# Performance work log

Measured on AMD Instinct MI355X. Metric: run time of the kernel, lower is better.

The kernel has to match this reference:

```python
"""Hybrid bidirectional encoder layer (parallel head groups, Hymba-style) applied to two request groups with shared weights.

Inputs:
  x_prompt (BATCH, SEQ, D_MODEL), x_sample (DEC_BATCH, DEC_SEQ, D_MODEL)
  c_prompt (BATCH, D_MODEL), c_sample (DEC_BATCH, D_MODEL)  per-sequence conditioning vectors
  weights stacked over DEPTH layers.
Outputs: (y_prompt (BATCH, SEQ, D_MODEL), y_sample (DEC_BATCH, DEC_SEQ, D_MODEL)).

Per layer: adaLN(c) -> shift/scale/gate; h = RMSNorm_pre(x)*(1+scale)+shift; one combined input
projection split into [pool | q | k | v | gate]; branch A = multi-scale centred mean pooling minus token,
per-group linear, per-channel scale; branch B = bidirectional retention (forward + backward chunkwise
scans with separate learned multi-scale decays, rotary q/k, per-head group norm); concat * SiLU(gate);
one output projection; RMSNorm_post; x + gate * post.
"""
import jax, jax.numpy as jnp
from jax import lax
import numpy as np

D_MODEL = 1024
BATCH = 8
SEQ = 8192
DEPTH = 1
DEC_BATCH = 8
DEC_SEQ = 4096

D_MIX = 2 * D_MODEL
D_POOL = D_MIX // 2
D_RET = D_MIX - D_POOL
POOL_WINDOWS = (2, 4, 8, 16)
N_POOL_GROUPS = len(POOL_WINDOWS)
POOL_GROUP = D_POOL // N_POOL_GROUPS
N_RET_HEADS = 8
RET_HEAD_DIM = D_RET // N_RET_HEADS
CHUNK = 128
ROPE_BASE = 10000.0
NORM_EPS = 1e-6
D_IN = D_POOL + 3 * D_RET + D_MIX


def rms_norm(x, g):
    xf = x.astype(jnp.float32)
    y = xf * lax.rsqrt(jnp.mean(xf * xf, axis=-1, keepdims=True) + NORM_EPS)
    return (y * g.astype(jnp.float32)).astype(x.dtype)


def multiscale_pool(u, w_grp, scale):
    """u: (B, S, D_POOL) -> (B, S, D_POOL) float32. Centred mean over [t-w/2, t+w/2) minus token."""
    B, S, _ = u.shape
    uf = u.astype(jnp.float32).reshape(B, S, N_POOL_GROUPS, POOL_GROUP)
    cs = jnp.concatenate([jnp.zeros((B, 1, N_POOL_GROUPS, POOL_GROUP), jnp.float32),
                          jnp.cumsum(uf, axis=1)], axis=1)
    t = np.arange(S)
    outs = []
    for g, w in enumerate(POOL_WINDOWS):
        lo = np.clip(t - w // 2, 0, S)
        hi = np.clip(t + w // 2, 0, S)
        csg = cs[:, :, g]
        win_sum = jnp.take(csg, hi, axis=1) - jnp.take(csg, lo, axis=1)
        mean = win_sum / jnp.asarray(hi - lo, jnp.float32)[None, :, None]
        outs.append(mean - uf[:, :, g])
    p = jnp.stack(outs, axis=2)
    p = jnp.einsum('bsgc,gcd->bsgd', p, w_grp.astype(jnp.float32)).reshape(B, S, D_POOL)
    return p * scale.astype(jnp.float32)


def rope(x, pos):
    """x: (B, H, S, d) float32, pos: (S,) float32."""
    half = x.shape[-1] // 2
    freqs = ROPE_BASE ** (-jnp.arange(half, dtype=jnp.float32) / half)
    ang = pos[:, None] * freqs[None, :]
    cos, sin = jnp.cos(ang), jnp.sin(ang)
    x1, x2 = x[..., :half], x[..., half:]
    return jnp.concatenate([x1 * cos - x2 * sin, x2 * cos + x1 * sin], axis=-1)


def log_decay(a):
    """gamma = 1 - 2^-a per head; returns log gamma (float32)."""
    return jnp.log1p(-jnp.exp2(-a.astype(jnp.float32)))


def chunk_retention(q, k, v, log_gamma, strict):
    """Chunkwise-recurrent retention o_t = sum_{s<=t (or s<t)} gamma^{t-s} (q_t.k_s) v_s.
    q, k, v: (B, H, S, d) float32; log_gamma: (H,)."""
    B, H, S, d = q.shape
    n = S // CHUNK
    to_chunks = lambda t: jnp.moveaxis(t.reshape(B, H, n, CHUNK, d), 2, 0)
    idx = jnp.arange(CHUNK, dtype=jnp.float32)
    diff = idx[:, None] - idx[None, :]
    mask = diff > 0 if strict else diff >= 0
    lg = log_gamma[:, None, None]
    D = jnp.where(mask[None], jnp.exp(jnp.where(mask, diff, 0.0)[None] * lg), 0.0)
    q_decay = jnp.exp((idx + 1.0)[None, :] * log_gamma[:, None])[..., None]
    k_decay = jnp.exp((CHUNK - 1.0 - idx)[None, :] * log_gamma[:, None])[..., None]
    chunk_decay = jnp.exp(CHUNK * log_gamma)[:, None, None]

    def step(state, inp):
        qc, kc, vc = inp
        inner = jnp.einsum('bhid,bhjd->bhij', qc, kc) * D
        o = (jnp.einsum('bhij,bhjv->bhiv', inner, vc)
             + jnp.einsum('bhid,bhdv->bhiv', qc * q_decay, state))
        state = state * chunk_decay + jnp.einsum('bhjd,bhjv->bhdv', kc * k_decay, vc)
        return state, o

    state0 = jnp.zeros((B, H, d, d), jnp.float32)
    _, o = lax.scan(step, state0, (to_chunks(q), to_chunks(k), to_chunks(v)))
    return jnp.moveaxis(o, 0, 2).reshape(B, H, S, d)


def bidir_retention(q, k, v, dec_f, dec_b):
    """q, k, v: (B, S, D_RET) -> (B, S, D_RET) float32."""
    B, S, _ = q.shape
    heads = lambda t: t.reshape(B, S, N_RET_HEADS, RET_HEAD_DIM).transpose(0, 2, 1, 3).astype(jnp.float32)
    pos = jnp.arange(S, dtype=jnp.float32)
    qh = rope(heads(q), pos)
    kh = rope(heads(k), pos) * (RET_HEAD_DIM ** -0.5)
    vh = heads(v)
    rev = lambda t: jnp.flip(t, axis=2)
    o_f = chunk_retention(qh, kh, vh, log_decay(dec_f), strict=False)
    o_b = rev(chunk_retention(rev(qh), rev(kh), rev(vh), log_decay(dec_b), strict=True))
    o = o_f + o_b
    mu = jnp.mean(o, axis=-1, keepdims=True)
    var = jnp.mean(jnp.square(o - mu), axis=-1, keepdims=True)
    o = (o - mu) * lax.rsqrt(var + NORM_EPS)
    return o.transpose(0, 2, 1, 3).reshape(B, S, D_RET)


def encoder_layer(x, c, ada_w, ada_b, g_pre, g_post, w_in, pool_w, pool_scale, dec_f, dec_b, w_out):
    mod = jnp.einsum('bd,de->be', jax.nn.silu(c), ada_w) + ada_b
    shift, scale, gate = jnp.split(mod, 3, axis=-1)
    h = rms_norm(x, g_pre) * (1.0 + scale[:, None, :]) + shift[:, None, :]
    proj = jnp.einsum('bsd,de->bse', h, w_in)
    u_pool, q, k, v, z = jnp.split(
        proj, [D_POOL, D_POOL + D_RET, D_POOL + 2 * D_RET, D_POOL + 3 * D_RET], axis=-1)
    y_pool = multiscale_pool(u_pool, pool_w, pool_scale)
    y_ret = bidir_retention(q, k, v, dec_f, dec_b)
    y = jnp.concatenate([y_pool, y_ret], axis=-1) * jax.nn.silu(z.astype(jnp.float32))
    out = jnp.einsum('bse,ed->bsd', y.astype(x.dtype), w_out)
    return x + gate[:, None, :] * rms_norm(out, g_post)


def setup_inputs(seed: int = 0) -> dict:
    key = jax.random.key(seed)
    ks = jax.random.split(key, 16)
    f32 = jnp.float32
    nrm = lambda k, shape, s: jax.random.normal(k, shape, f32) * s
    base_decay = 5.0 + jnp.arange(N_RET_HEADS, dtype=f32)
    return {
        "x_prompt": nrm(ks[0], (BATCH, SEQ, D_MODEL), 1.0),
        "x_sample": nrm(ks[1], (DEC_BATCH, DEC_SEQ, D_MODEL), 1.0),
        "c_prompt": nrm(ks[2], (BATCH, D_MODEL), 1.0),
        "c_sample": nrm(ks[3], (DEC_BATCH, D_MODEL), 1.0),
        "ada_w": nrm(ks[4], (DEPTH, D_MODEL, 3 * D_MODEL), D_MODEL ** -0.5),
        "ada_b": nrm(ks[5], (DEPTH, 3 * D_MODEL), 0.02),
        "norm_pre": 1.0 + nrm(ks[6], (DEPTH, D_MODEL), 0.02),
        "norm_post": 1.0 + nrm(ks[7], (DEPTH, D_MODEL), 0.02),
        "w_in": nrm(ks[8], (DEPTH, D_MODEL, D_IN), D_MODEL ** -0.5),
        "pool_w": nrm(ks[9], (DEPTH, N_POOL_GROUPS, POOL_GROUP, POOL_GROUP), POOL_GROUP ** -0.5),
        "pool_scale": 1.0 + nrm(ks[10], (DEPTH, D_POOL), 0.02),
        "ret_decay_fwd": base_decay[None, :] + nrm(ks[11], (DEPTH, N_RET_HEADS), 0.1),
        "ret_decay_bwd": base_decay[None, :] + nrm(ks[12], (DEPTH, N_RET_HEADS), 0.1),
        "w_out": nrm(ks[13], (DEPTH, D_MIX, D_MODEL), D_MIX ** -0.5),
    }


def reference(x_prompt, x_sample, c_prompt, c_sample, ada_w, ada_b, norm_pre, norm_post,
              w_in, pool_w, pool_scale, ret_decay_fwd, ret_decay_bwd, w_out):
    y_prompt = x_prompt
    y_sample = x_sample
    for l in range(DEPTH):
        params = (ada_w[l], ada_b[l], norm_pre[l], norm_post[l], w_in[l], pool_w[l],
                  pool_scale[l], ret_decay_fwd[l], ret_decay_bwd[l], w_out[l])
        y_prompt = encoder_layer(y_prompt, c_prompt, *params)
        y_sample = encoder_layer(y_sample, c_sample, *params)
    return (y_prompt, y_sample)
```

## Files before the change

### kernel.hip

```cpp
#include <hip/hip_runtime.h>
#include <hip/hip_cooperative_groups.h>
#include <cstdio>
#include <cstdint>
namespace cg = cooperative_groups;

#define LAS __attribute__((address_space(3)))
typedef unsigned short bf16_t;
typedef short bf16x8 __attribute__((ext_vector_type(8)));
typedef float f32x4 __attribute__((ext_vector_type(4)));
typedef unsigned u32x4 __attribute__((ext_vector_type(4)));
typedef unsigned u32x2 __attribute__((ext_vector_type(2)));

constexpr int NTHR = 512, NWAVES = 8;
constexpr int DM = 1024, DIN = 6144, DMIX = 2048;
constexpr int T_P = 65536, T_S = 32768, T_ALL = 98304, S_P = 8192, S_S = 4096;
constexpr float EPS = 1e-6f;
constexpr size_t MiB = 1u << 20;
constexpr size_t WS_MOD = 0;
constexpr size_t WS_WIN = 1 * MiB;
constexpr size_t WS_WOUT = 13 * MiB;
constexpr size_t WS_PART = 17 * MiB;
constexpr size_t WS_H = 24 * MiB;
constexpr size_t WS_U = 216 * MiB;
constexpr size_t WS_Q = 408 * MiB;
constexpr size_t WS_K = 600 * MiB;
constexpr size_t WS_VT = 792 * MiB;
constexpr size_t WS_END = 984 * MiB;
constexpr int LDS_BYTES = 147456;

__device__ __forceinline__ unsigned pk_bf16(float lo, float hi) { unsigned r; asm("v_cvt_pk_bf16_f32 %0, %1, %2" : "=v"(r) : "v"(lo), "v"(hi)); return r; }
__device__ __forceinline__ float bf_lo(unsigned u) { return __uint_as_float(u << 16); }
__device__ __forceinline__ float bf_hi(unsigned u) { return __uint_as_float(u & 0xffff0000u); }
__device__ __forceinline__ float wave_sum(float v) {
#pragma unroll
    for (int o = 1; o < 64; o <<= 1) v += __shfl_xor(v, o);
    return v;
}
__device__ __forceinline__ float silu_f(float z) { return z * __builtin_amdgcn_rcpf(1.0f + __builtin_amdgcn_exp2f(-1.4426950408889634f * z)); }
__device__ __forceinline__ void row_info(int m, int& b16, int& pos) { if (m < T_P) { b16 = m >> 13; pos = m & 8191; } else { const int mm = m - T_P; b16 = 8 + (mm >> 12); pos = mm & 4095; } }

namespace pg8 {
constexpr int BM = 256, BK = 64, HALF = 128, HTB = HALF * BK * 2, STAGE_BYTES = 8 * HTB, NXCD = 8, WGM = 8;
__host__ __device__ __forceinline__ int lds_byte(int r, int c) { const int st = (r >> 4) * 2 + (c >> 5), rr = r & 15, cc = c & 31, ob = rr * 64 + cc * 2; return st * 1024 + (ob ^ (((ob >> 9) & 1) << 5)); }
__host__ __device__ __forceinline__ void stage_rc(int b, int& R, int& C) { const int st = b / 1024, sb = b % 1024, swz = sb ^ (((sb >> 9) & 1) << 5); R = (st >> 1) * 16 + swz / 64; C = (st & 1) * 32 + (swz % 64) / 2; }
__host__ __device__ __forceinline__ int perm32(int rho) { const int n = rho >> 4, i = rho & 15; return 8 * (i >> 2) + 4 * n + (i & 3); }

struct Unit { const char* a; const char* b; int pm, pn; };

__device__ __forceinline__ bool order_next(int i, int G, int c, int nM, int nN, int& pm, int& pn) {
    const int nwg = nM * nN; const long L = (long)i * G + c; if (L >= nwg) return false;
    int wgid = (int)L; { const int q = nwg / NXCD, r = nwg % NXCD, xcd = wgid % NXCD, off = wgid / NXCD; wgid = (xcd < r ? xcd * (q + 1) : r * (q + 1) + (xcd - r) * q) + off; }
    const int nig = WGM * nN, gid = wgid / nig, fm = gid * WGM, gsz = (nM - fm) < WGM ? (nM - fm) : WGM;
    pm = fm + ((wgid % nig) % gsz); pn = (wgid % nig) / gsz; return true;
}

template <class Epi, class Sched>
__device__ __forceinline__ void gemm_phase(LAS unsigned char* lds, const int K, const Sched& S, const Epi& E) {
    const int tid = threadIdx.x, wid = __builtin_amdgcn_readfirstlane(tid >> 6), lane = tid & 63, wr = wid >> 2, wc = wid & 3, fr = lane & 15, fq = lane >> 4;
    const int nt = K / BK;
    unsigned voffA[2], voffB[2];
#pragma unroll
    for (int i = 0; i < 2; ++i) { int R, C; stage_rc(tid * 16 + i * 8192, R, C); const int Rb = (R & ~31) + perm32(R & 31);
        voffA[i] = (unsigned)(R * K + C) * 2u; voffB[i] = (unsigned)(Rb * K + C) * 2u; }
    const size_t kstep = (size_t)(BK * 2);
    const size_t hstep = (size_t)HALF * K * 2;
    const unsigned ldsw = (unsigned)wid * 1024u;
    const int aoff = lds_byte(wr * 64 + fr, fq * 8), boff = lds_byte(wc * 32 + fr, fq * 8);
#define PG8_SA(b, h) (((b) * 2 + (h)) * HTB)
#define PG8_SB(b, h) ((4 + (b) * 2 + (h)) * HTB)
#define PG8_STAGE(bufoff, gbase, voff) do { _Pragma("unroll") for (int _i = 0; _i < 2; ++_i) \
        __builtin_amdgcn_global_load_lds((const unsigned*)((const char*)(gbase) + (voff)[_i]), (LAS unsigned*)(lds + (bufoff) + ldsw + _i * 8192), 16, 0, 0); } while (0)
#define PG8_LDA(dst, b, h) do { _Pragma("unroll") for (int m = 0; m < 4; ++m) _Pragma("unroll") for (int k = 0; k < 2; ++k) dst[m][k] = *(const LAS bf16x8*)(lds + PG8_SA(b, h) + aoff + m * 2048 + k * 1024); } while (0)
#define PG8_LDB(dst, b, h) do { _Pragma("unroll") for (int n = 0; n < 2; ++n) _Pragma("unroll") for (int k = 0; k < 2; ++k) dst[n][k] = *(const LAS bf16x8*)(lds + PG8_SB(b, h) + boff + n * 2048 + k * 1024); } while (0)
#define PG8_MMA(ai, bj, At, Bt) do { __builtin_amdgcn_s_setprio(1); _Pragma("unroll") for (int m = 0; m < 4; ++m) _Pragma("unroll") for (int n = 0; n < 2; ++n) _Pragma("unroll") for (int k = 0; k < 2; ++k) \
        acc[ai][bj][m][n] = __builtin_amdgcn_mfma_f32_16x16x32_bf16(Bt[n][k], At[m][k], acc[ai][bj][m][n], 0, 0, 0); __builtin_amdgcn_s_setprio(0); } while (0)
#define PG8_WAIT_V(n) asm volatile("s_waitcnt vmcnt(" #n ")" ::: "memory")
#define PG8_WAIT_L(n) asm volatile("s_waitcnt lgkmcnt(" #n ")" ::: "memory")
#define PG8_BAR __builtin_amdgcn_s_barrier()
#define PG8_SCHED __builtin_amdgcn_sched_barrier(0)
    Unit cur, nxt; int ui = 0;
    if (!S.next(0, cur)) return;
    f32x4 acc[2][2][4][2];
#pragma unroll
    for (int a = 0; a < 2; ++a)
#pragma unroll
        for (int b = 0; b < 2; ++b)
#pragma unroll
            for (int m = 0; m < 4; ++m)
#pragma unroll
                for (int n = 0; n < 2; ++n) acc[a][b][m][n] = (f32x4){0.f, 0.f, 0.f, 0.f};
    bf16x8 At[4][2], B0[2][2], B1[2][2];
    const char* cA = cur.a; const char* cB = cur.b;
    PG8_STAGE(PG8_SB(0, 0), cB, voffB); PG8_STAGE(PG8_SB(0, 1), cB + hstep, voffB); PG8_STAGE(PG8_SA(0, 0), cA, voffA); PG8_STAGE(PG8_SA(0, 1), cA + hstep, voffA);
    if (wr == 1) PG8_BAR;
    PG8_WAIT_V(2); PG8_BAR;
    PG8_STAGE(PG8_SB(1, 0), cB + kstep, voffB); PG8_STAGE(PG8_SA(1, 0), cA + kstep, voffA); PG8_STAGE(PG8_SB(1, 1), cB + hstep + kstep, voffB);
    PG8_WAIT_V(6); PG8_BAR;
    for (;;) {
        const bool has_next = S.next(ui + 1, nxt);
        const char* nA = has_next ? nxt.a : cA; const char* nB = has_next ? nxt.b : cB;
        for (int t = 0; t < nt; t += 2) {
            const bool last = (t == nt - 2);
            const char* a1 = cA + (size_t)(t + 1) * kstep;
            const char* a2 = last ? nA : cA + (size_t)(t + 2) * kstep; const char* b2 = last ? nB : cB + (size_t)(t + 2) * kstep;
            const char* a3 = a2 + kstep; const char* b3 = b2 + kstep;
            PG8_LDB(B0, 0, 0); PG8_LDB(B1, 0, 1); PG8_SCHED; PG8_LDA(At, 0, 0); PG8_STAGE(PG8_SA(1, 1), a1 + hstep, voffA);
            PG8_WAIT_V(8); PG8_WAIT_L(0); PG8_BAR; PG8_MMA(0, 0, At, B0); PG8_MMA(0, 1, At, B1); PG8_BAR; PG8_SCHED;
            PG8_LDA(At, 0, 1); PG8_STAGE(PG8_SB(0, 0), b2, voffB); PG8_STAGE(PG8_SB(0, 1), b2 + hstep, voffB); PG8_STAGE(PG8_SA(0, 0), a2, voffA);
            PG8_WAIT_V(8); PG8_WAIT_L(0); PG8_BAR; PG8_MMA(1, 0, At, B0); PG8_MMA(1, 1, At, B1); PG8_BAR; PG8_SCHED;
            PG8_LDB(B0, 1, 0); PG8_LDB(B1, 1, 1); PG8_SCHED; PG8_LDA(At, 1, 0); PG8_STAGE(PG8_SA(0, 1), a2 + hstep, voffA);
            PG8_WAIT_V(8); PG8_WAIT_L(0); PG8_BAR; PG8_MMA(0, 0, At, B0); PG8_MMA(0, 1, At, B1); PG8_BAR; PG8_SCHED;
            PG8_LDA(At, 1, 1); PG8_STAGE(PG8_SB(1, 0), b3, voffB); PG8_STAGE(PG8_SB(1, 1), b3 + hstep, voffB); PG8_STAGE(PG8_SA(1, 0), a3, voffA);
            PG8_WAIT_V(8); PG8_WAIT_L(0); PG8_BAR; PG8_MMA(1, 0, At, B0); PG8_MMA(1, 1, At, B1); PG8_BAR; PG8_SCHED;
        }
        if (wr == 0) PG8_BAR;
        E(acc, cur, wr, wc, fr, fq);
        if (!has_next) break;
#pragma unroll
        for (int a = 0; a < 2; ++a)
#pragma unroll
            for (int b = 0; b < 2; ++b)
#pragma unroll
                for (int m = 0; m < 4; ++m)
#pragma unroll
                    for (int n = 0; n < 2; ++n) acc[a][b][m][n] = (f32x4){0.f, 0.f, 0.f, 0.f};
        cur = nxt; cA = nA; cB = nB; ++ui;
        if (wr == 1) PG8_BAR;
    }
    PG8_WAIT_V(0);
    PG8_BAR;
#undef PG8_SA
#undef PG8_SB
#undef PG8_STAGE
#undef PG8_LDA
#undef PG8_LDB
#undef PG8_MMA
#undef PG8_WAIT_V
#undef PG8_WAIT_L
#undef PG8_BAR
#undef PG8_SCHED
}
}

struct Args { const float* in[14]; float* out; unsigned char* ws; int ph_lo, ph_hi; };

struct Ctx {
    const float *xp, *xs, *cp, *cs, *ada_w, *ada_b, *g_pre, *g_post, *w_in, *pool_w, *pool_scale, *dec_f, *dec_b, *w_out;
    float* out; unsigned char* ws;
    float* mod; bf16_t *WinT, *WoutT; float* part; bf16_t *H, *U, *Q, *Kb, *VT, *Z, *KV, *OUTB;
    int tid, lane, wave, G, bid;
};
__device__ __forceinline__ const float* x_row(const Ctx& F, int m) { return m < T_P ? F.xp + (size_t)m * DM : F.xs + (size_t)(m - T_P) * DM; }

__device__ __forceinline__ int colmap(int rho) {
    const int pn = rho >> 8;
    if (pn < 4 || pn >= 12) return rho;
    const int s = rho & 255, bj = s >> 7, sp = s & 127;
    return 1024 * (pn >> 2) + (2 * (pn & 3) + (sp >> 6)) * 128 + 64 * bj + (sp & 63);
}
__device__ __forceinline__ void p0_write_tile(bf16_t* WT, int Kdst, int row0, int k0, LAS float* scr, int lane) {
    asm volatile("s_waitcnt lgkmcnt(0)" ::: "memory");
    const int c = lane & 7;
#pragma unroll
    for (int j = 0; j < 4; ++j) { const int n = (lane >> 3) + 8 * j; const LAS float* s = scr + (8 * c) * 33 + n;
        u32x4 o; o.x = pk_bf16(s[0 * 33], s[1 * 33]); o.y = pk_bf16(s[2 * 33], s[3 * 33]); o.z = pk_bf16(s[4 * 33], s[5 * 33]); o.w = pk_bf16(s[6 * 33], s[7 * 33]);
        *(u32x4*)(WT + (size_t)(row0 + n) * Kdst + k0 + 8 * c) = o; }
    asm volatile("s_waitcnt lgkmcnt(0)" ::: "memory");
}
__device__ __forceinline__ void p0_transpose_item(const float* W, int N, int k0, int n0src, bf16_t* WT, int Kdst, int row0, LAS float* scr, int lane) {
#pragma unroll 8
    for (int i = 0; i < 32; ++i) { const int kk = 2 * i + (lane >> 5); scr[kk * 33 + (lane & 31)] = W[(size_t)(k0 + kk) * N + n0src + (lane & 31)]; }
    p0_write_tile(WT, Kdst, row0, k0, scr, lane);
}
__device__ __forceinline__ void p0_fold_item(const Ctx& F, int item, LAS float* scr, int lane) {
    const int kb = item >> 5, nb = item & 31, k0 = 64 * kb, rho0 = 32 * nb, g = rho0 >> 8, d0 = rho0 & 255;
    const int kl = lane >> 3, dg = lane & 7;
    f32x4 acc[8];
#pragma unroll
    for (int q = 0; q < 8; ++q) acc[q] = (f32x4){0.f, 0.f, 0.f, 0.f};
    const float* pw0 = F.pool_w + (size_t)g * 65536 + d0 + 4 * dg;
    const float* wi0 = F.w_in + (size_t)(k0 + kl) * DIN + g * 256;
#pragma unroll 4
    for (int c = 0; c < 256; c += 4) {
        f32x4 pw[4];
#pragma unroll
        for (int cc = 0; cc < 4; ++cc) pw[cc] = *(const f32x4*)(pw0 + (size_t)(c + cc) * 256);
#pragma unroll
        for (int q = 0; q < 8; ++q) { const f32x4 wv = *(const f32x4*)(wi0 + (size_t)(8 * q) * DIN + c);
            acc[q] += wv.x * pw[0] + wv.y * pw[1] + wv.z * pw[2] + wv.w * pw[3]; }
    }
#pragma unroll
    for (int q = 0; q < 8; ++q)
#pragma unroll
        for (int e = 0; e < 4; ++e) scr[(kl + 8 * q) * 33 + 4 * dg + e] = acc[q][e];
    p0_write_tile(F.WinT, DM, rho0, k0, scr, lane);
}
__device__ __forceinline__ void p0_prologue(const Ctx& F, LAS unsigned char* lds) {
    LAS float* scr = (LAS float*)(lds + F.wave * 16384);
    if (F.bid < 48) {
        LAS float* sv = scr; LAS float* red = (LAS float*)(lds + F.wave * 16384 + 12288);
        const int kw0 = 128 * F.wave;
        for (int idx = F.lane; idx < 2048; idx += 64) { const int r = idx >> 7, kk = idx & 127;
            const float c = r < 8 ? F.cp[r * DM + kw0 + kk] : F.cs[(r - 8) * DM + kw0 + kk]; sv[idx] = silu_f(c); }
        asm volatile("s_waitcnt lgkmcnt(0)" ::: "memory");
        float a16[16];
#pragma unroll
        for (int r = 0; r < 16; ++r) a16[r] = 0.f;
        const float* wp = F.ada_w + (size_t)kw0 * 3072 + 64 * F.bid + F.lane;
#pragma unroll 8
        for (int kk = 0; kk < 128; ++kk) { const float wv = wp[(size_t)kk * 3072];
#pragma unroll
            for (int r = 0; r < 16; ++r) a16[r] += sv[r * 128 + kk] * wv; }
#pragma unroll
        for (int r = 0; r < 16; ++r) red[r * 64 + F.lane] = a16[r];
        __syncthreads();
        for (int o = F.tid; o < 1024; o += NTHR) { const int r = o >> 6, col = o & 63; float s = F.ada_b[64 * F.bid + col];
#pragma unroll
            for (int w = 0; w < 8; ++w) s += *((LAS float*)(lds + w * 16384 + 12288) + r * 64 + col);
            F.mod[r * 3072 + 64 * F.bid + col] = s; }
    }
    const int gw = F.bid * NWAVES + F.wave, NGW = F.G * NWAVES;
    constexpr int I_FOLD = 512, I_IN = 16 * 160, I_OUT = 32 * 32;
    for (int it = gw; it < I_FOLD + I_IN + I_OUT; it += NGW) {
        int r = it;
        if (r < I_FOLD) { p0_fold_item(F, r, scr, F.lane); continue; } r -= I_FOLD;
        if (r < I_IN) { const int kb = r / 160, nb = r % 160, rho0 = 1024 + 32 * nb; p0_transpose_item(F.w_in, DIN, 64 * kb, colmap(rho0), F.WinT, DM, rho0, scr, F.lane); continue; } r -= I_IN;
        { const int kb = r >> 5, nb = r & 31; p0_transpose_item(F.w_out, DM, 64 * kb, 32 * nb, F.WoutT, DMIX, 32 * nb, scr, F.lane); }
    }
}

__device__ __forceinline__ void p1_prenorm(const Ctx& F) {
    const int gw = F.bid * NWAVES + F.wave, NGW = F.G * NWAVES;
    for (int gi = gw; gi < T_ALL / 16; gi += NGW) {
        const int m0 = gi * 16; int b16, pos; row_info(m0, b16, pos);
        const float* md = F.mod + b16 * 3072;
        f32x4 ga[4], sh[4];
#pragma unroll
        for (int j = 0; j < 4; ++j) { const int c = 4 * F.lane + 256 * j; const f32x4 g = *(const f32x4*)(F.g_pre + c), sc = *(const f32x4*)(md + 1024 + c);
            ga[j] = g * (sc + 1.0f); sh[j] = *(const f32x4*)(md + c); }
        for (int r = 0; r < 16; ++r) {
            const f32x4* xr = (const f32x4*)x_row(F, m0 + r) + F.lane;
            f32x4 v[4]; float s = 0.f;
#pragma unroll
            for (int j = 0; j < 4; ++j) { v[j] = xr[64 * j]; s += (v[j].x * v[j].x + v[j].y * v[j].y) + (v[j].z * v[j].z + v[j].w * v[j].w); }
            const float rstd = rsqrtf(wave_sum(s) * (1.f / DM) + EPS);
            u32x2* o8 = (u32x2*)(F.H + (size_t)(m0 + r) * DM) + F.lane;
#pragma unroll
            for (int j = 0; j < 4; ++j) { const f32x4 y = v[j] * rstd * ga[j] + sh[j]; u32x2 w; w.x = pk_bf16(y.x, y.y); w.y = pk_bf16(y.z, y.w); o8[64 * j] = w; }
        }
    }
}

struct SchedIn {
    const char* H; const char* W; int G, c;
    __device__ __forceinline__ bool next(int i, pg8::Unit& u) const {
        int pm, pn; if (!pg8::order_next(i, G, c, T_ALL / 256, DIN / 256, pm, pn)) return false;
        const size_t tstep = (size_t)256 * DM * 2; const char* hp = H + (size_t)pm * tstep; const char* wp = W + (size_t)pn * tstep;
        const bool sw = (pn >= 12 && pn < 16);
        u.a = sw ? wp : hp; u.b = sw ? hp : wp; u.pm = pm; u.pn = pn; return true;
    }
};
struct EpiIn {
    bf16_t *U, *Q, *Kb, *VT, *Z;
    __device__ __forceinline__ void operator()(const f32x4 (&acc)[2][2][4][2], const pg8::Unit& u, int wr, int wc, int fr, int fq) const {
        const int pm = u.pm, pn = u.pn;
        if (pn < 4) {
#pragma unroll
            for (int ai = 0; ai < 2; ++ai)
#pragma unroll
                for (int m = 0; m < 4; ++m) { bf16_t* rp = U + (size_t)(pm * 256 + ai * 128 + wr * 64 + m * 16 + fr) * DM + pn * 256 + wc * 32 + 8 * fq;
#pragma unroll
                    for (int bj = 0; bj < 2; ++bj) { const f32x4 v0 = acc[ai][bj][m][0], v1 = acc[ai][bj][m][1];
                        u32x4 w; w.x = pk_bf16(v0[0], v0[1]); w.y = pk_bf16(v0[2], v0[3]); w.z = pk_bf16(v1[0], v1[1]); w.w = pk_bf16(v1[2], v1[3]);
                        *(u32x4*)(rp + bj * 128) = w; } }
        } else if (pn < 12) {
            const bool isk = pn >= 8; bf16_t* base = isk ? Kb : Q; const float scl = isk ? 0.08838834764831845f : 1.0f;
            const int head = 2 * (pn & 3) + (wc >> 1), dlo = 32 * (wc & 1) + 8 * fq;
            const int pos0 = pm < 256 ? (pm & 31) * 256 : ((pm - 256) & 15) * 256;
            float cf[8];
#pragma unroll
            for (int e = 0; e < 8; ++e) cf[e] = __builtin_amdgcn_exp2f(-(float)(dlo + e) * 0.20762050593046014f) * 0.15915494309189535f;
#pragma unroll
            for (int ai = 0; ai < 2; ++ai)
#pragma unroll
                for (int m = 0; m < 4; ++m) {
                    const int rl = ai * 128 + wr * 64 + m * 16 + fr; const float fpos = (float)(pos0 + rl);
                    float o1[8], o2[8];
#pragma unroll
                    for (int e = 0; e < 8; ++e) {
                        const float rev = fpos * cf[e]; const float fr_ = __builtin_amdgcn_fractf(rev);
                        const float sn = __builtin_amdgcn_sinf(fr_), cs = __builtin_amdgcn_cosf(fr_);
                        const float x1 = acc[ai][0][m][e >> 2][e & 3], x2 = acc[ai][1][m][e >> 2][e & 3];
                        o1[e] = (x1 * cs - x2 * sn) * scl; o2[e] = (x2 * cs + x1 * sn) * scl;
                    }
                    bf16_t* rp = base + (size_t)(pm * 256 + rl) * DM + head * 128 + dlo;
                    u32x4 w1, w2; w1.x = pk_bf16(o1[0], o1[1]); w1.y = pk_bf16(o1[2], o1[3]); w1.z = pk_bf16(o1[4], o1[5]); w1.w = pk_bf16(o1[6], o1[7]);
                    w2.x = pk_bf16(o2[0], o2[1]); w2.y = pk_bf16(o2[2], o2[3]); w2.z = pk_bf16(o2[4], o2[5]); w2.w = pk_bf16(o2[6], o2[7]);
                    *(u32x4*)rp = w1; *(u32x4*)(rp + 64) = w2;
                }
        } else if (pn < 16) {
            int b, t0, S; size_t gbase;
            if (pm < 256) { b = pm >> 5; t0 = (pm & 31) * 256; S = S_P; gbase = 0; } else { const int q = pm - 256; b = q >> 4; t0 = (q & 15) * 256; S = S_S; gbase = (size_t)64 * 128 * S_P; }
#pragma unroll
            for (int ai = 0; ai < 2; ++ai)
#pragma unroll
                for (int m = 0; m < 4; ++m) { const int head = 2 * (pn - 12) + ai, dv = wr * 64 + m * 16 + fr;
                    bf16_t* rp = VT + gbase + ((size_t)(b * 8 + head) * 128 + dv) * S + t0 + wc * 32 + 8 * fq;
#pragma unroll
                    for (int bj = 0; bj < 2; ++bj) { const f32x4 v0 = acc[ai][bj][m][0], v1 = acc[ai][bj][m][1];
                        u32x4 w; w.x = pk_bf16(v0[0], v0[1]); w.y = pk_bf16(v0[2], v0[3]); w.z = pk_bf16(v1[0], v1[1]); w.w = pk_bf16(v1[2], v1[3]);
                        *(u32x4*)(rp + bj * 128) = w; } }
        } else {
#pragma unroll
            for (int ai = 0; ai < 2; ++ai)
#pragma unroll
                for (int m = 0; m < 4; ++m) { bf16_t* rp = Z + (size_t)(pm * 256 + ai * 128 + wr * 64 + m * 16 + fr) * DMIX + (pn - 16) * 256 + wc * 32 + 8 * fq;
#pragma unroll
                    for (int bj = 0; bj < 2; ++bj) { const f32x4 v0 = acc[ai][bj][m][0], v1 = acc[ai][bj][m][1];
                        u32x4 w; w.x = pk_bf16(silu_f(v0[0]), silu_f(v0[1])); w.y = pk_bf16(silu_f(v0[2]), silu_f(v0[3])); w.z = pk_bf16(silu_f(v1[0]), silu_f(v1[1])); w.w = pk_bf16(silu_f(v1[2]), silu_f(v1[3]));
                        *(u32x4*)(rp + bj * 128) = w; } }
        }
// ... 20 lines not shown
        LAS u32x2* d = (LAS u32x2*)(Kl + row * 264 + c * 16); d[0] = (u32x2){v.x, v.y}; d[1] = (u32x2){v.z, v.w}; }
#pragma unroll
    for (int p = 0; p < 8; ++p) { const int idx = p * NTHR + tid, row = idx >> 5, c = idx & 31;
        const u32x4 v = *(const u32x4*)(R.vt + (size_t)row * R.S + c * 8);
        *(LAS u32x4*)(Vl + row * 528 + c * 16) = v; }
    __syncthreads();
    const int dir = w >> 2, dk0 = (w & 3) * 32;
    const float lg2 = log2_gamma(dir ? F.dec_b : F.dec_f, R.h);
    f32x4 acc[2][8];
#pragma unroll
    for (int mt = 0; mt < 2; ++mt)
#pragma unroll
        for (int nt = 0; nt < 8; ++nt) acc[mt][nt] = (f32x4){0.f, 0.f, 0.f, 0.f};
    const LAS bf16_t* Ks = (const LAS bf16_t*)Kl;
#pragma unroll 2
    for (int kk = 0; kk < 8; ++kk) {
        float wj[8];
#pragma unroll
        for (int e = 0; e < 8; ++e) { const int j = 32 * kk + 8 * g + e; wj[e] = __builtin_amdgcn_exp2f(lg2 * (float)(dir ? j : 255 - j)); }
        bf16x8 af[2];
#pragma unroll
        for (int mt = 0; mt < 2; ++mt) { const int dk = dk0 + 16 * mt + l15; float t[8];
#pragma unroll
            for (int e = 0; e < 8; ++e) t[e] = __uint_as_float((unsigned)Ks[(32 * kk + 8 * g + e) * 132 + dk] << 16) * wj[e];
            u32x4 pa; pa.x = pk_bf16(t[0], t[1]); pa.y = pk_bf16(t[2], t[3]); pa.z = pk_bf16(t[4], t[5]); pa.w = pk_bf16(t[6], t[7]);
            af[mt] = __builtin_bit_cast(bf16x8, pa); }
#pragma unroll
        for (int nt = 0; nt < 8; ++nt) { const bf16x8 bfr = *(const LAS bf16x8*)(Vl + (16 * nt + l15) * 528 + (32 * kk + 8 * g) * 2);
#pragma unroll
            for (int mt = 0; mt < 2; ++mt) acc[mt][nt] = __builtin_amdgcn_mfma_f32_16x16x32_bf16(af[mt], bfr, acc[mt][nt], 0, 0, 0); }
    }
    bf16_t* kv = F.KV + (size_t)it * 32768 + dir * 16384;
#pragma unroll
    for (int mt = 0; mt < 2; ++mt)
#pragma unroll
        for (int nt = 0; nt < 8; ++nt) { const f32x4 v = acc[mt][nt]; u32x2 o; o.x = pk_bf16(v[0], v[1]); o.y = pk_bf16(v[2], v[3]);
            *(u32x2*)(kv + (16 * nt + l15) * 128 + dk0 + 16 * mt + 4 * g) = o; }
    __syncthreads();
}

__device__ __forceinline__ void acc8(float (&s)[8], const u32x4 v, float sg) {
    s[0] += sg * bf_lo(v.x); s[1] += sg * bf_hi(v.x); s[2] += sg * bf_lo(v.y); s[3] += sg * bf_hi(v.y); s[4] += sg * bf_lo(v.z); s[5] += sg * bf_hi(v.z); s[6] += sg * bf_lo(v.w); s[7] += sg * bf_hi(v.w);
}
__device__ __forceinline__ void pool_item(const Ctx& F, int pt, LAS unsigned char* lds) {
    const int tid = F.tid, cg8 = tid & 127, tq = tid >> 7, ch = 8 * cg8, half = 1 << (cg8 >> 5);
    const int m0 = pt * 32; int b16, pos0; row_info(m0, b16, pos0);
    const int S = m0 < T_P ? S_P : S_S; const int mseq = m0 - pos0;
    const bf16_t* ub = F.U + (size_t)mseq * DM;
    u32x4 stg[12];
#pragma unroll
    for (int p = 0; p < 12; ++p) { const int idx = p * NTHR + tid, row = idx >> 7, c = idx & 127, pos = pos0 - 8 + row;
        stg[p] = (pos >= 0 && pos < S) ? *(const u32x4*)(ub + (size_t)pos * DM + c * 8) : (u32x4){0u, 0u, 0u, 0u}; }
    bf16_t* zp = F.Z + (size_t)(m0 + 8 * tq) * DMIX + ch;
    u32x4 zv[8];
#pragma unroll
    for (int r = 0; r < 8; ++r) zv[r] = *(const u32x4*)(zp + (size_t)r * DMIX);
#pragma unroll
    for (int p = 0; p < 12; ++p) { const int idx = p * NTHR + tid; *(LAS u32x4*)(lds + (idx >> 7) * 2048 + (idx & 127) * 16) = stg[p]; }
    __syncthreads();
    float ps[8];
    { const f32x4 a = *(const f32x4*)(F.pool_scale + ch), b = *(const f32x4*)(F.pool_scale + ch + 4); ps[0] = a.x; ps[1] = a.y; ps[2] = a.z; ps[3] = a.w; ps[4] = b.x; ps[5] = b.y; ps[6] = b.z; ps[7] = b.w; }
    const LAS unsigned char* col = lds + cg8 * 16;
    const int t0 = 8 * tq;
    float sum[8];
#pragma unroll
    for (int e = 0; e < 8; ++e) sum[e] = 0.f;
    for (int s2 = 0; s2 < 2 * half; ++s2) acc8(sum, *(const LAS u32x4*)(col + (t0 + 8 - half + s2) * 2048), 1.0f);
#pragma unroll
    for (int r = 0; r < 8; ++r) {
        const int t = t0 + r, pos = pos0 + t;
        if (r > 0) { acc8(sum, *(const LAS u32x4*)(col + (t + 7 + half) * 2048), 1.0f); acc8(sum, *(const LAS u32x4*)(col + (t + 7 - half) * 2048), -1.0f); }
        const int lo = max(pos - half, 0), hi = min(pos + half, S); const float inv = 1.0f / (float)(hi - lo);
        const u32x4 c = *(const LAS u32x4*)(col + (t + 8) * 2048), z = zv[r];
        float y[8];
        y[0] = (sum[0] * inv - bf_lo(c.x)) * ps[0] * bf_lo(z.x); y[1] = (sum[1] * inv - bf_hi(c.x)) * ps[1] * bf_hi(z.x);
        y[2] = (sum[2] * inv - bf_lo(c.y)) * ps[2] * bf_lo(z.y); y[3] = (sum[3] * inv - bf_hi(c.y)) * ps[3] * bf_hi(z.y);
        y[4] = (sum[4] * inv - bf_lo(c.z)) * ps[4] * bf_lo(z.z); y[5] = (sum[5] * inv - bf_hi(c.z)) * ps[5] * bf_hi(z.z);
        y[6] = (sum[6] * inv - bf_lo(c.w)) * ps[6] * bf_lo(z.w); y[7] = (sum[7] * inv - bf_hi(c.w)) * ps[7] * bf_hi(z.w);
        u32x4 o; o.x = pk_bf16(y[0], y[1]); o.y = pk_bf16(y[2], y[3]); o.z = pk_bf16(y[4], y[5]); o.w = pk_bf16(y[6], y[7]);
        *(u32x4*)(zp + (size_t)r * DMIX) = o;
    }
    __syncthreads();
}

__device__ __forceinline__ void rb_scan(const Ctx& F) {
    for (int q = F.bid; q < 1024; q += F.G) {
        const int seq = q >> 3, dir = (q >> 2) & 1, quarter = q & 3;
        const int nsc = seq < 64 ? 32 : 16, it0 = seq < 64 ? seq * 32 : 2048 + (seq - 64) * 16, h = seq & 7;
        const float Gd = __builtin_amdgcn_exp2f(256.0f * log2_gamma(dir ? F.dec_b : F.dec_f, h));
        bf16_t* base = F.KV + (size_t)it0 * 32768 + dir * 16384 + quarter * 4096 + F.tid * 8;
        float st[8];
#pragma unroll
        for (int e = 0; e < 8; ++e) st[e] = 0.f;
        for (int s0 = 0; s0 < nsc; s0 += 4) {
            u32x4 v[4];
#pragma unroll
            for (int u = 0; u < 4; ++u) { const int sc = dir ? nsc - 1 - (s0 + u) : s0 + u; v[u] = *(const u32x4*)(base + (size_t)sc * 32768); }
#pragma unroll
            for (int u = 0; u < 4; ++u) { const int sc = dir ? nsc - 1 - (s0 + u) : s0 + u;
                u32x4 o; o.x = pk_bf16(st[0], st[1]); o.y = pk_bf16(st[2], st[3]); o.z = pk_bf16(st[4], st[5]); o.w = pk_bf16(st[6], st[7]);
                *(u32x4*)(base + (size_t)sc * 32768) = o;
                st[0] = st[0] * Gd + bf_lo(v[u].x); st[1] = st[1] * Gd + bf_hi(v[u].x); st[2] = st[2] * Gd + bf_lo(v[u].y); st[3] = st[3] * Gd + bf_hi(v[u].y);
                st[4] = st[4] * Gd + bf_lo(v[u].z); st[5] = st[5] * Gd + bf_hi(v[u].z); st[6] = st[6] * Gd + bf_lo(v[u].w); st[7] = st[7] * Gd + bf_hi(v[u].w); }
        }
    }
}

__device__ __forceinline__ unsigned rc_voff(int lane, int v, unsigned pitch) { const int rsub = lane >> 4, cpos = lane & 15; return (unsigned)rsub * pitch + (unsigned)((cpos ^ (4 * v + rsub)) << 4); }
__device__ __forceinline__ void rc_issue_A(const Ctx& F, const RItem& R, int h2, LAS unsigned char* buf, int w, int lane) {
    const bool isk = w < 4; const unsigned pitch = isk ? 2048u : 2u * (unsigned)R.S;
    const char* ub = isk ? (const char*)(F.Kb + (size_t)(R.m0 + 128 * h2) * DM + R.h * 128) : (const char*)(R.vt + 128 * h2);
    LAS unsigned char* lb = buf + (isk ? 0 : 32768) + (w & 3) * 8192;
    unsigned vo[4];
#pragma unroll
    for (int v = 0; v < 4; ++v) vo[v] = rc_voff(lane, v, pitch);
#pragma unroll
    for (int i = 0; i < 8; ++i) {
        const int qq = 8 * (w & 3) + i;
        __builtin_amdgcn_global_load_lds((const unsigned*)(ub + (size_t)(4 * qq) * pitch + vo[i & 3]), (LAS unsigned*)(lb + i * 1024), 16, 0, 0);
    }
}
__device__ __forceinline__ void rc_issue_B(const Ctx& F, int it, LAS unsigned char* buf, int w, int lane) {
    const char* ub = (const char*)(F.KV + (size_t)it * 32768) + w * 8192;
    LAS unsigned char* lb = buf + w * 8192;
    unsigned vo[4];
#pragma unroll
    for (int v = 0; v < 4; ++v) vo[v] = rc_voff(lane, v, 256u);
#pragma unroll
    for (int i = 0; i < 8; ++i)
        __builtin_amdgcn_global_load_lds((const unsigned*)(ub + i * 1024 + vo[i & 3]), (LAS unsigned*)(lb + i * 1024), 16, 0, 0);
}
__device__ __forceinline__ void rc_load_q(const Ctx& F, const RItem& R, int w, int l15, int g, bf16x8 (&qf)[2][4]) {
#pragma unroll
    for (int n2 = 0; n2 < 2; ++n2)
#pragma unroll
        for (int kk = 0; kk < 4; ++kk) qf[n2][kk] = *(const bf16x8*)(F.Q + (size_t)(R.m0 + 32 * w + 16 * n2 + l15) * DM + R.h * 128 + 32 * kk + 8 * g);
}
__device__ __forceinline__ void rc_half(const LAS unsigned char* buf, const LAS float* tab, int h2, const bf16x8 (&qf)[2][4], f32x4 (&o)[8][2],
                                        const float (&fa)[2], const float (&ba)[2], const int (&irow)[2], int l15, int g) {
#pragma unroll 1
    for (int k2 = 0; k2 < 4; ++k2) {
        f32x4 s[2][2];
#pragma unroll
        for (int jj = 0; jj < 2; ++jj)
#pragma unroll
            for (int n2 = 0; n2 < 2; ++n2) s[jj][n2] = (f32x4){0.f, 0.f, 0.f, 0.f};
#pragma unroll
        for (int jj = 0; jj < 2; ++jj)
#pragma unroll
            for (int kk = 0; kk < 4; ++kk) { const bf16x8 a = *(const LAS bf16x8*)(buf + (16 * (2 * k2 + jj) + l15) * 256 + (((4 * kk + g) ^ l15) << 4));
#pragma unroll
                for (int n2 = 0; n2 < 2; ++n2) s[jj][n2] = __builtin_amdgcn_mfma_f32_16x16x32_bf16(a, qf[n2][kk], s[jj][n2], 0, 0, 0); }
        const int jb = 128 * h2 + 32 * k2 + 4 * g;
        f32x4 tf[2], tb[2];
#pragma unroll
        for (int jj = 0; jj < 2; ++jj) { tf[jj] = *(const LAS f32x4*)(tab + jb + 16 * jj); tb[jj] = *(const LAS f32x4*)(tab + 256 + jb + 16 * jj); }
        bf16x8 pf[2];
#pragma unroll
        for (int n2 = 0; n2 < 2; ++n2) { float p[8];
#pragma unroll
            for (int jj = 0; jj < 2; ++jj)
#pragma unroll
                for (int r = 0; r < 4; ++r) { const int j = jb + 16 * jj + r; const float d = (j <= irow[n2]) ? fa[n2] * tf[jj][r] : ba[n2] * tb[jj][r]; p[4 * jj + r] = s[jj][n2][r] * d; }
            u32x4 pp; pp.x = pk_bf16(p[0], p[1]); pp.y = pk_bf16(p[2], p[3]); pp.z = pk_bf16(p[4], p[5]); pp.w = pk_bf16(p[6], p[7]);
            pf[n2] = __builtin_bit_cast(bf16x8, pp); }
#pragma unroll
        for (int mt = 0; mt < 8; ++mt) { const LAS unsigned char* vp = buf + 32768 + (16 * mt + l15) * 256 + 8 * (g & 1); const int c0 = 4 * k2 + (g >> 1);
            const u32x2 lo = *(const LAS u32x2*)(vp + ((c0 ^ l15) << 4)), hi = *(const LAS u32x2*)(vp + (((c0 + 2) ^ l15) << 4));
            const bf16x8 a = __builtin_bit_cast(bf16x8, (u32x4){lo.x, lo.y, hi.x, hi.y});
#pragma unroll
            for (int n2 = 0; n2 < 2; ++n2) o[mt][n2] = __builtin_amdgcn_mfma_f32_16x16x32_bf16(a, pf[n2], o[mt][n2], 0, 0, 0);
            if (mt & 1) __builtin_amdgcn_sched_barrier(0); }
    }
}
#define RC_WAIT_BAR() do { asm volatile("s_waitcnt vmcnt(0)" ::: "memory"); __syncthreads(); } while (0)
__device__ __forceinline__ void rc_phase(const Ctx& F, LAS unsigned char* lds) {
    const int tid = F.tid, w = F.wave;
    const int nitems = (3072 - F.bid + F.G - 1) / F.G;
    if (nitems <= 0) return;
    LAS float* tabs = (LAS float*)(lds + 131072);
    RItem R = ritem(F, F.bid);
    bf16x8 qf[2][4];
    rc_issue_A(F, R, 0, lds, w, F.lane);
    rc_load_q(F, R, w, F.lane & 15, F.lane >> 4, qf);
    for (int n = 0; n < nitems; ++n) {
        int lane_o = F.lane; asm volatile("" : "+v"(lane_o));
        const int lane = lane_o, l15 = lane & 15, g = lane >> 4;
        const int it = F.bid + n * F.G, par = n & 1;
        LAS unsigned char* b0 = lds + par * 65536; LAS unsigned char* b1 = lds + (par ^ 1) * 65536;
        LAS float* tab = tabs + par * 512;
        const float lg2f = log2_gamma(F.dec_f, R.h), lg2b = log2_gamma(F.dec_b, R.h);
        tab[tid] = tid < 256 ? __builtin_amdgcn_exp2f(-lg2f * (float)tid) : __builtin_amdgcn_exp2f(lg2b * (float)(tid - 256));
        float fa[2], ba[2]; int irow[2];
#pragma unroll
        for (int n2 = 0; n2 < 2; ++n2) { irow[n2] = 32 * w + 16 * n2 + l15; fa[n2] = __builtin_amdgcn_exp2f(lg2f * (float)irow[n2]); ba[n2] = __builtin_amdgcn_exp2f(-lg2b * (float)irow[n2]); }
        f32x4 o[8][2];
#pragma unroll
        for (int mt = 0; mt < 8; ++mt)
#pragma unroll
            for (int n2 = 0; n2 < 2; ++n2) o[mt][n2] = (f32x4){0.f, 0.f, 0.f, 0.f};
        RC_WAIT_BAR();
        rc_issue_A(F, R, 1, b1, w, lane);
        rc_half(b0, tab, 0, qf, o, fa, ba, irow, l15, g);
        RC_WAIT_BAR();
        rc_issue_B(F, it, b0, w, lane);
        rc_half(b1, tab, 1, qf, o, fa, ba, irow, l15, g);
        RC_WAIT_BAR();
        const bool more = (n + 1 < nitems);
        RItem Rn = R;
        if (more) { Rn = ritem(F, it + F.G); rc_issue_A(F, Rn, 0, b1, w, lane); }
        {
            float qfd[2], qbd[2];
#pragma unroll
            for (int n2 = 0; n2 < 2; ++n2) { qfd[n2] = __builtin_amdgcn_exp2f(lg2f * (float)(irow[n2] + 1)); qbd[n2] = __builtin_amdgcn_exp2f(lg2b * (float)(256 - irow[n2])); }
#pragma unroll
            for (int mt = 0; mt < 8; ++mt) {
                f32x4 tf[2], tb[2];
#pragma unroll
                for (int n2 = 0; n2 < 2; ++n2) { tf[n2] = (f32x4){0.f, 0.f, 0.f, 0.f}; tb[n2] = (f32x4){0.f, 0.f, 0.f, 0.f}; }
#pragma unroll
                for (int kk = 0; kk < 4; ++kk) { const LAS unsigned char* sp = b0 + (16 * mt + l15) * 256 + (((4 * kk + g) ^ l15) << 4);
                    const bf16x8 af = *(const LAS bf16x8*)sp, ab = *(const LAS bf16x8*)(sp + 32768);
#pragma unroll
                    for (int n2 = 0; n2 < 2; ++n2) { tf[n2] = __builtin_amdgcn_mfma_f32_16x16x32_bf16(af, qf[n2][kk], tf[n2], 0, 0, 0); tb[n2] = __builtin_amdgcn_mfma_f32_16x16x32_bf16(ab, qf[n2][kk], tb[n2], 0, 0, 0); } }
#pragma unroll
                for (int n2 = 0; n2 < 2; ++n2) o[mt][n2] += tf[n2] * qfd[n2] + tb[n2] * qbd[n2];
                __builtin_amdgcn_sched_barrier(0);
            }
        }
        bf16_t* zbase = F.Z + (size_t)(R.m0 + 32 * w + l15) * DMIX + 1024 + R.h * 128 + 4 * g;
        if (more) { R = Rn; rc_load_q(F, R, w, l15, g, qf); }
#pragma unroll
        for (int n2 = 0; n2 < 2; ++n2) {
            float s1 = 0.f;
#pragma unroll
            for (int mt = 0; mt < 8; ++mt) s1 += (o[mt][n2][0] + o[mt][n2][1]) + (o[mt][n2][2] + o[mt][n2][3]);
            s1 += __shfl_xor(s1, 16); s1 += __shfl_xor(s1, 32);
            const float mu = s1 * (1.0f / 128.0f); float s2 = 0.f;
#pragma unroll
            for (int mt = 0; mt < 8; ++mt) { const f32x4 d = o[mt][n2] - mu; s2 += (d[0] * d[0] + d[1] * d[1]) + (d[2] * d[2] + d[3] * d[3]); }
            s2 += __shfl_xor(s2, 16); s2 += __shfl_xor(s2, 32);
            const float rs = rsqrtf(s2 * (1.0f / 128.0f) + EPS);
            bf16_t* zp = zbase + (size_t)(16 * n2) * DMIX;
#pragma unroll
            for (int mt = 0; mt < 8; ++mt) { const u32x2 z = *(const u32x2*)(zp + 16 * mt); const f32x4 d = (o[mt][n2] - mu) * rs;
                u32x2 ov; ov.x = pk_bf16(d[0] * bf_lo(z.x), d[1] * bf_hi(z.x)); ov.y = pk_bf16(d[2] * bf_lo(z.y), d[3] * bf_hi(z.y));
                *(u32x2*)(zp + 16 * mt) = ov; }
        }
    }
    RC_WAIT_BAR();
}

struct SchedOut {
    const char* Y; const char* W; int G, c;
    __device__ __forceinline__ bool next(int i, pg8::Unit& u) const {
        int pm, pn; if (!pg8::order_next(i, G, c, T_ALL / 256, DM / 256, pm, pn)) return false;
        const size_t tstep = (size_t)256 * DMIX * 2; u.a = Y + (size_t)pm * tstep; u.b = W + (size_t)pn * tstep; u.pm = pm; u.pn = pn; return true;
    }
};
struct EpiOut {
    bf16_t* O; float* part;
    __device__ __forceinline__ void operator()(const f32x4 (&acc)[2][2][4][2], const pg8::Unit& u, int wr, int wc, int fr, int fq) const {
#pragma unroll
        for (int ai = 0; ai < 2; ++ai)
#pragma unroll
            for (int m = 0; m < 4; ++m) { const size_t row = (size_t)(u.pm * 256 + ai * 128 + wr * 64 + m * 16 + fr); bf16_t* rp = O + row * DM + u.pn * 256 + wc * 32 + 8 * fq; float ss = 0.f;
#pragma unroll
                for (int bj = 0; bj < 2; ++bj) { const f32x4 v0 = acc[ai][bj][m][0], v1 = acc[ai][bj][m][1];
                    ss += (v0[0] * v0[0] + v0[1] * v0[1]) + (v0[2] * v0[2] + v0[3] * v0[3]) + (v1[0] * v1[0] + v1[1] * v1[1]) + (v1[2] * v1[2] + v1[3] * v1[3]);
                    u32x4 w; w.x = pk_bf16(v0[0], v0[1]); w.y = pk_bf16(v0[2], v0[3]); w.z = pk_bf16(v1[0], v1[1]); w.w = pk_bf16(v1[2], v1[3]);
                    *(u32x4*)(rp + bj * 128) = w; }
                ss += __shfl_xor(ss, 16); ss += __shfl_xor(ss, 32);
                if (fq == 0) part[row * 16 + u.pn * 4 + wc] = ss; }
    }
};

__device__ __forceinline__ void p7_final(const Ctx& F) {
    const int gw = F.bid * NWAVES + F.wave, NGW = F.G * NWAVES;
    for (int gi = gw; gi < T_ALL / 16; gi += NGW) {
        const int m0 = gi * 16; int b16, pos; row_info(m0, b16, pos);
        const float* md = F.mod + b16 * 3072 + 2048;
        f32x4 gg[4];
#pragma unroll
        for (int j = 0; j < 4; ++j) { const int c = 4 * F.lane + 256 * j; gg[j] = *(const f32x4*)(F.g_post + c) * *(const f32x4*)(md + c); }
        for (int r = 0; r < 16; ++r) {
            const int m = m0 + r;
            float ss = F.part[(size_t)m * 16 + (F.lane & 15)];
            ss += __shfl_xor(ss, 1); ss += __shfl_xor(ss, 2); ss += __shfl_xor(ss, 4); ss += __shfl_xor(ss, 8);
            const float rstd = rsqrtf(ss * (1.f / DM) + EPS);
            const f32x4* xr = (const f32x4*)x_row(F, m) + F.lane;
            const u32x2* orow = (const u32x2*)(F.OUTB + (size_t)m * DM) + F.lane;
            f32x4* dst = (f32x4*)(F.out + (size_t)m * DM) + F.lane;
#pragma unroll
            for (int j = 0; j < 4; ++j) { const u32x2 ov = orow[64 * j]; const f32x4 xv = xr[64 * j];
                f32x4 y; y.x = xv.x + gg[j].x * (bf_lo(ov.x) * rstd); y.y = xv.y + gg[j].y * (bf_hi(ov.x) * rstd); y.z = xv.z + gg[j].z * (bf_lo(ov.y) * rstd); y.w = xv.w + gg[j].w * (bf_hi(ov.y) * rstd);
                dst[64 * j] = y; }
        }
    }
}

#ifndef PROBE_DUP
#define PROBE_DUP 0
#endif
__global__ void __launch_bounds__(NTHR, 2) fwd_megakernel(Args args) {
    extern __shared__ __attribute__((aligned(16))) unsigned char smem[];
    cg::grid_group grid = cg::this_grid();
    LAS unsigned char* lds = (LAS unsigned char*)smem;
    Ctx F;
    F.xp = args.in[0]; F.xs = args.in[1]; F.cp = args.in[2]; F.cs = args.in[3]; F.ada_w = args.in[4]; F.ada_b = args.in[5]; F.g_pre = args.in[6]; F.g_post = args.in[7];
    F.w_in = args.in[8]; F.pool_w = args.in[9]; F.pool_scale = args.in[10]; F.dec_f = args.in[11]; F.dec_b = args.in[12]; F.w_out = args.in[13];
    F.out = args.out; F.ws = args.ws;
    F.mod = (float*)(args.ws + WS_MOD); F.WinT = (bf16_t*)(args.ws + WS_WIN); F.WoutT = (bf16_t*)(args.ws + WS_WOUT); F.part = (float*)(args.ws + WS_PART);
    F.H = (bf16_t*)(args.ws + WS_H); F.U = (bf16_t*)(args.ws + WS_U); F.Q = (bf16_t*)(args.ws + WS_Q); F.Kb = (bf16_t*)(args.ws + WS_K); F.VT = (bf16_t*)(args.ws + WS_VT);
    F.Z = (bf16_t*)args.out; F.KV = (bf16_t*)(args.ws + WS_H); F.OUTB = (bf16_t*)(args.ws + WS_U);
    F.tid = threadIdx.x; F.lane = F.tid & 63; F.wave = __builtin_amdgcn_readfirstlane(F.tid >> 6); F.G = gridDim.x; F.bid = blockIdx.x;
    const int lo = args.ph_lo, hi = args.ph_hi;
#define IN(k) (lo <= (k) && (k) < hi)
#define SEAM(k) do { if (IN(k) && IN((k) + 1)) grid.sync(); } while (0)
    if (IN(0)) { p0_prologue(F, lds); if (PROBE_DUP == 10) { __syncthreads(); p0_prologue(F, lds); } } SEAM(0);
    if (IN(1)) { p1_prenorm(F); if (PROBE_DUP == 11) p1_prenorm(F); } SEAM(1);
    if (IN(2)) { for (int rep = 0; rep < (PROBE_DUP == 2 ? 2 : 1); ++rep) { SchedIn S{(const char*)F.H, (const char*)F.WinT, F.G, F.bid}; EpiIn E{F.U, F.Q, F.Kb, F.VT, F.Z}; pg8::gemm_phase<EpiIn, SchedIn>(lds, DM, S, E); } } SEAM(2);
    if (IN(3)) {
        for (int it = F.bid; it < 3072; it += F.G) ra_item(F, it, lds);
        for (int pt = F.bid; pt < T_ALL / 32; pt += F.G) pool_item(F, pt, lds);
    } SEAM(3);
    if (IN(4)) { rb_scan(F); } SEAM(4);
    if (IN(5)) { rc_phase(F, lds); } SEAM(5);
    if (IN(6)) { for (int rep = 0; rep < (PROBE_DUP == 6 ? 2 : 1); ++rep) { SchedOut S{(const char*)F.Z, (const char*)F.WoutT, F.G, F.bid}; EpiOut E{F.OUTB, F.part}; pg8::gemm_phase<EpiOut, SchedOut>(lds, DMIX, S, E); } } SEAM(6);
    if (IN(7)) { p7_final(F); if (PROBE_DUP == 17) p7_final(F); }
}

#ifndef N_LAUNCH_MODE
#define N_LAUNCH_MODE 1
#endif

extern "C" void kernel_launch(void* const* d_in, const int* in_sizes, int n_in, void* d_out, int out_size, void* d_ws, size_t ws_size, hipStream_t stream) {
    static int grid = 0;
    if (grid == 0) {
        if (n_in != 14 || out_size != T_ALL * DM || ws_size < WS_END) { fprintf(stderr, "kernel_launch: unexpected shapes (n_in %d out %d ws %zu)\n", n_in, out_size, ws_size); grid = -1; return; }
        int dev = 0, cus = 0, per_cu = 0;
        hipGetDevice(&dev); hipDeviceGetAttribute(&cus, hipDeviceAttributeMultiprocessorCount, dev);
        if (hipFuncSetAttribute((const void*)fwd_megakernel, hipFuncAttributeMaxDynamicSharedMemorySize, LDS_BYTES) != hipSuccess) { fprintf(stderr, "kernel_launch: hipFuncSetAttribute failed\n"); grid = -1; return; }
        if (hipOccupancyMaxActiveBlocksPerMultiprocessor(&per_cu, (const void*)fwd_megakernel, NTHR, LDS_BYTES) != hipSuccess || per_cu < 1) { fprintf(stderr, "kernel_launch: occupancy query says %d\n", per_cu); per_cu = 1; }
        (void)hipGetLastError();
        grid = cus * per_cu;
        fprintf(stderr, "kernel_launch: cus %d per_cu %d grid %d\n", cus, per_cu, grid);
    }
    if (grid < 0) return;
    Args a{};
    for (int i = 0; i < 14; ++i) a.in[i] = (const float*)d_in[i];
    a.out = (float*)d_out; a.ws = (unsigned char*)d_ws;
#if N_LAUNCH_MODE == 1
    a.ph_lo = 0; a.ph_hi = 8;
    void* kargs[] = {&a};
    hipError_t e = hipLaunchCooperativeKernel((const void*)fwd_megakernel, dim3(grid), dim3(NTHR), kargs, LDS_BYTES, stream);
    if (e != hipSuccess) fprintf(stderr, "kernel_launch: cooperative launch failed: %s (grid %d)\n", hipGetErrorString(e), grid);
#else
    for (int p = 0; p < 8; ++p) { a.ph_lo = p; a.ph_hi = p + 1; hipLaunchKernelGGL(fwd_megakernel, dim3(grid), dim3(NTHR), LDS_BYTES, stream, a); }
#endif
}
```

Baseline: 2.600 ms.

## Replace cooperative grid syncs with hierarchical per-XCD atomic barrier

Swaps the cooperative-groups grid.sync at each phase seam for a custom two-level barrier: blocks first arrive on a per-XCD counter, then one leader per XCD arrives on a top-level counter, and release is broadcast back through per-XCD generation words. The aim is to cut grid-wide synchronisation latency across the megakernel's many phase seams by keeping most atomic traffic within each XCD. In exchange it adds spin loops with a timeout escape, counter initialisation in workspace, and one remaining grid.sync after the prologue. Seams now sync unconditionally even when a phase range excludes the neighbouring phase, and a timeout would silently break ordering.

```diff
diff --git a/kernel.hip b/kernel.hip
--- a/kernel.hip
+++ b/kernel.hip
@@ -17,6 +17,7 @@
 constexpr float EPS = 1e-6f;
 constexpr size_t MiB = 1u << 20;
 constexpr size_t WS_MOD = 0;
+constexpr size_t WS_BAR = 512 * 1024;
 constexpr size_t WS_WIN = 1 * MiB;
 constexpr size_t WS_WOUT = 13 * MiB;
 constexpr size_t WS_PART = 17 * MiB;
@@ -643,6 +644,74 @@
 #ifndef PROBE_DUP
 #define PROBE_DUP 0
 #endif
+#define XB_TMO      128
+#define XB_XCNT(j)  (256  + 64 * (j))
+#define XB_XSUB(j)  (1280 + 64 * (j))
+#define XB_XGEN(j)  (2304 + 64 * (j))
+#define XB_TOP      3328
+#define XB_TOPGEN   3392
+#define XCD_BAR_WORDS 3456
+#define XB_SPIN_CAP (1u << 18)
+
+__device__ __forceinline__ unsigned xb_ld(unsigned* p)              { return __hip_atomic_load(p, __ATOMIC_RELAXED, __HIP_MEMORY_SCOPE_AGENT); }
+__device__ __forceinline__ unsigned xb_add(unsigned* p, unsigned v) { return __hip_atomic_fetch_add(p, v, __ATOMIC_RELAXED, __HIP_MEMORY_SCOPE_AGENT); }
+__device__ __forceinline__ unsigned xb_xcc_id() { return (unsigned)__builtin_amdgcn_s_getreg((3 << 11) | 20) & 0xFu; }
+#define XB_SPIN(cond, bar) do { unsigned _sp = 0; while (cond) { __builtin_amdgcn_s_sleep(1); \
+    if ((++_sp & 255u) == 0u) { if (xb_ld(&(bar)[XB_TMO])) break; if (_sp > XB_SPIN_CAP) { atomicAdd(&(bar)[XB_TMO], 1u); break; } } } } while (0)
+
+struct XcdBarrier {
+    unsigned* bar; unsigned x;
+    volatile LAS unsigned* st;
+};
+
+__device__ __forceinline__ XcdBarrier xcd_barrier_post(unsigned* bar, volatile LAS unsigned* st) {
+    XcdBarrier b; b.bar = bar; b.x = xb_xcc_id(); b.st = st;
+    if (threadIdx.x == 0) (void)xb_add(&bar[XB_XCNT(b.x)], 1u);
+    return b;
+}
+__device__ __forceinline__ void xcd_barrier_complete(unsigned* bar, unsigned x, unsigned& nloc, unsigned& nx) {
+    const unsigned G = gridDim.x * gridDim.y * gridDim.z;
+    unsigned sum, cnt, mine, sp = 0u;
+    for (;;) {
+        sum = 0u; cnt = 0u; mine = 0u;
+#pragma unroll
+        for (unsigned j = 0; j < 16; ++j) { const unsigned c = xb_ld(&bar[XB_XCNT(j)]); sum += c; cnt += (c > 0u) ? 1u : 0u; mine = (j == x) ? c : mine; }
+        if (sum == G) break;
+        __builtin_amdgcn_s_sleep(1);
+        if ((++sp & 255u) == 0u) { if (xb_ld(&bar[XB_TMO])) break; if (sp > XB_SPIN_CAP) { atomicAdd(&bar[XB_TMO], 1u); break; } }
+    }
+    nloc = mine > 0u ? mine : 1u; nx = cnt > 0u ? cnt : 1u;
+}
+
+__device__ __forceinline__ void xcd_barrier(const XcdBarrier& b) {
+    asm volatile("s_waitcnt vmcnt(0)" ::: "memory");
+    __syncthreads();
+    if (threadIdx.x == 0) {
+        unsigned* bar = b.bar;
+        __builtin_amdgcn_s_waitcnt(0);
+        unsigned nloc = b.st[0], nx = b.st[1];
+        if (nloc == 0u) { xcd_barrier_complete(bar, b.x, nloc, nx); b.st[0] = nloc; b.st[1] = nx; }
+        const unsigned old = xb_add(&bar[XB_XSUB(b.x)], 1u);
+        const unsigned gen = old / nloc;
+        if (old + 1u == (gen + 1u) * nloc) {
+            __builtin_amdgcn_fence(__ATOMIC_RELEASE, "agent");
+            asm volatile("s_waitcnt vmcnt(0)" ::: "memory");
+            const unsigned og = xb_add(&bar[XB_TOP], 1u);
+            const unsigned tg = og / nx;
+            if (og + 1u == (tg + 1u) * nx) xb_add(&bar[XB_TOPGEN], 1u);
+            else XB_SPIN(xb_ld(&bar[XB_TOPGEN]) == tg, bar);
+            __builtin_amdgcn_fence(__ATOMIC_ACQUIRE, "agent");
+            xb_add(&bar[XB_XGEN(b.x)], 1u);
+            asm volatile("s_waitcnt vmcnt(0)" ::: "memory");
+        } else {
+            XB_SPIN(xb_ld(&bar[XB_XGEN(b.x)]) == gen, bar);
+            __builtin_amdgcn_fence(__ATOMIC_ACQUIRE, "agent");
+            asm volatile("s_waitcnt vmcnt(0)" ::: "memory");
+        }
+    }
+    __syncthreads();
+}
+
 __global__ void __launch_bounds__(NTHR, 2) fwd_megakernel(Args args) {
     extern __shared__ __attribute__((aligned(16))) unsigned char smem[];
     cg::grid_group grid = cg::this_grid();
@@ -657,8 +726,15 @@
     F.tid = threadIdx.x; F.lane = F.tid & 63; F.wave = __builtin_amdgcn_readfirstlane(F.tid >> 6); F.G = gridDim.x; F.bid = blockIdx.x;
     const int lo = args.ph_lo, hi = args.ph_hi;
 #define IN(k) (lo <= (k) && (k) < hi)
-#define SEAM(k) do { if (IN(k) && IN((k) + 1)) grid.sync(); } while (0)
-    if (IN(0)) { p0_prologue(F, lds); if (PROBE_DUP == 10) { __syncthreads(); p0_prologue(F, lds); } } SEAM(0);
+    volatile LAS unsigned* bst = (volatile LAS unsigned*)(lds + LDS_BYTES - 64);
+    unsigned* barw = (unsigned*)(args.ws + WS_BAR);
+    if (F.tid < 2) bst[F.tid] = 0u;
+    if (F.bid == 0) for (int i = F.tid; i < XCD_BAR_WORDS; i += NTHR) barw[i] = 0u;
+    __syncthreads();
+    if (IN(0)) { p0_prologue(F, lds); }
+    grid.sync();
+    const XcdBarrier xbar = xcd_barrier_post(barw, bst);
+#define SEAM(k) do { xcd_barrier(xbar); } while (0)
     if (IN(1)) { p1_prenorm(F); if (PROBE_DUP == 11) p1_prenorm(F); } SEAM(1);
     if (IN(2)) { for (int rep = 0; rep < (PROBE_DUP == 2 ? 2 : 1); ++rep) { SchedIn S{(const char*)F.H, (const char*)F.WinT, F.G, F.bid}; EpiIn E{F.U, F.Q, F.Kb, F.VT, F.Z}; pg8::gemm_phase<EpiIn, SchedIn>(lds, DM, S, E); } } SEAM(2);
     if (IN(3)) {
```

Measured after the change: 2.530 ms. -2.7%, faster.
